# Kernel optimization log

Hardware: AMD Instinct MI355X
Metric: run time of the kernel (lower is better)

## Reference

```python
"""One layer of a hybrid decoder trunk (Hymba-style parallel head groups) with adaLN conditioning.

Layer (macaron, pre-RMSNorm, adaLN-modulated by per-sequence vector c):
  x = x + 1/2 * g1 * SwiGLU_1(mod(rms(x), s1, a1))
  x = x + g2 * W_out( concat[ StickBreakingAttn(q,k,v) , B * conv3(C * u) ] ),  [q,k,v,B,C,u] = mod(rms(x), s2, a2) @ W_in
  x = x + 1/2 * g3 * SwiGLU_2(mod(rms(x), s3, a3))
where mod(h, shift, scale) = h * (1 + scale) + shift and (shift, scale, gate) x 3 = silu(c) @ W_ada + b_ada.

Inputs:  x (BATCH, SEQ, D_MODEL), c (BATCH, D_MODEL), per-layer weights stacked on a leading DEPTH axis.
Output:  (BATCH, SEQ, D_MODEL).
"""
import math
import jax, jax.numpy as jnp
from jax import lax
import numpy as np

D_MODEL = 2048
BATCH = 2
SEQ = 4096
DEPTH = 1

HEAD_DIM = 128
ATTN_WIDTH = D_MODEL // 2
N_ATTN_HEADS = ATTN_WIDTH // HEAD_DIM
CONV_WIDTH = D_MODEL - ATTN_WIDTH
CONV_K = 3
IN_WIDTH = 3 * ATTN_WIDTH + 3 * CONV_WIDTH
D_FF = ((8 * D_MODEL // 3 + 255) // 256) * 256
N_MOD = 9
Q_BLOCK = 128
FFN_RES = 0.5
EPS = 1e-6


def rms_norm(h):
    hf = h.astype(jnp.float32)
    hf = hf * lax.rsqrt(jnp.mean(hf * hf, axis=-1, keepdims=True) + EPS)
    return hf.astype(h.dtype)


def rms_norm_gain(h, gain):
    return rms_norm(h) * gain


def modulate(h, shift, scale):
    return h * (1.0 + scale[:, None, :]) + shift[:, None, :]


def swiglu(h, w_gu, w_down):
    gate, up = jnp.split(h @ w_gu, 2, axis=-1)
    return (jax.nn.silu(gate) * up) @ w_down


def stick_breaking_attention(q, k, v):
    """q,k,v (B,H,S,Dh). Strictly causal stick-breaking attention.
    A[t,s] = sigmoid(z_ts) * prod_{s<j<t} (1 - sigmoid(z_tj)), z = q.k / sqrt(Dh), s < t.
    Swept over 128-query blocks; block b reads only keys [0, (b+1)*128)."""
    seq = q.shape[2]
    inv_sqrt_d = 1.0 / math.sqrt(q.shape[-1])
    qf = q.astype(jnp.float32)
    kf = k.astype(jnp.float32)
    outs = []
    for b in range(seq // Q_BLOCK):
        t0, t1 = b * Q_BLOCK, (b + 1) * Q_BLOCK
        z = jnp.einsum('bhtd,bhsd->bhts', qf[:, :, t0:t1], kf[:, :, :t1]) * inv_sqrt_d
        t_idx = t0 + jnp.arange(Q_BLOCK)[:, None]
        s_idx = jnp.arange(t1)[None, :]
        causal = s_idx < t_idx
        log_fail = jnp.where(causal, jax.nn.log_sigmoid(-z), 0.0)
        log_tail = lax.cumsum(log_fail, axis=3, reverse=True) - log_fail
        a = jnp.where(causal, jnp.exp(jax.nn.log_sigmoid(z) + log_tail), 0.0)
        outs.append(jnp.einsum('bhts,bhsd->bhtd', a.astype(v.dtype), v[:, :, :t1]))
    return jnp.concatenate(outs, axis=2)


def causal_short_conv(u, w):
    """Depthwise causal conv over positions. u (B,S,C), w (K,C): y[t] = sum_k w[k] * u[t-K+1+k]."""
    ch = u.shape[-1]
    return lax.conv_general_dilated(
        u, w[:, None, :], window_strides=(1,), padding=[(CONV_K - 1, 0)],
        dimension_numbers=('NWC', 'WIO', 'NWC'), feature_group_count=ch)


def hybrid_mixer(h, w_in, q_norm_w, k_norm_w, conv_w, w_out):
    bsz, seq, _ = h.shape
    proj = h @ w_in
    offs = np.cumsum([ATTN_WIDTH, ATTN_WIDTH, ATTN_WIDTH, CONV_WIDTH, CONV_WIDTH])
    q, k, v, gate_b, gate_c, u = jnp.split(proj, list(offs), axis=-1)
    def heads(t):
        return t.reshape(bsz, seq, N_ATTN_HEADS, HEAD_DIM)
    q = rms_norm_gain(heads(q), q_norm_w).transpose(0, 2, 1, 3)
    k = rms_norm_gain(heads(k), k_norm_w).transpose(0, 2, 1, 3)
    v = heads(v).transpose(0, 2, 1, 3)
    attn = stick_breaking_attention(q, k, v).transpose(0, 2, 1, 3).reshape(bsz, seq, ATTN_WIDTH)
    conv = gate_b * causal_short_conv(gate_c * u, conv_w)
    return jnp.concatenate([attn, conv], axis=-1) @ w_out


def setup_inputs(seed: int = 0) -> dict:
    key = jax.random.key(seed)
    ks = jax.random.split(key, 13)
    f32 = jnp.float32
    def nrm(k, shape, scale):
        return jax.random.normal(k, shape, f32) * scale
    return {
        "x": nrm(ks[0], (BATCH, SEQ, D_MODEL), 1.0),
        "c": nrm(ks[1], (BATCH, D_MODEL), 1.0),
        "w_ada": nrm(ks[2], (DEPTH, D_MODEL, N_MOD * D_MODEL), 0.5 * D_MODEL ** -0.5),
        "b_ada": nrm(ks[3], (DEPTH, N_MOD * D_MODEL), 0.02),
        "w1_gu": nrm(ks[4], (DEPTH, D_MODEL, 2 * D_FF), D_MODEL ** -0.5),
        "w1_down": nrm(ks[5], (DEPTH, D_FF, D_MODEL), D_FF ** -0.5),
        "w_in": nrm(ks[6], (DEPTH, D_MODEL, IN_WIDTH), D_MODEL ** -0.5),
        "q_norm_w": 1.0 + nrm(ks[7], (DEPTH, HEAD_DIM), 0.02),
        "k_norm_w": 1.0 + nrm(ks[8], (DEPTH, HEAD_DIM), 0.02),
        "conv_w": nrm(ks[9], (DEPTH, CONV_K, CONV_WIDTH), CONV_K ** -0.5),
        "w_out": nrm(ks[10], (DEPTH, D_MODEL, D_MODEL), D_MODEL ** -0.5),
        "w2_gu": nrm(ks[11], (DEPTH, D_MODEL, 2 * D_FF), D_MODEL ** -0.5),
        "w2_down": nrm(ks[12], (DEPTH, D_FF, D_MODEL), D_FF ** -0.5),
    }


def reference(x, c, w_ada, b_ada, w1_gu, w1_down, w_in, q_norm_w, k_norm_w,
              conv_w, w_out, w2_gu, w2_down):
    c_act = jax.nn.silu(c)
    for l in range(DEPTH):
        mod = c_act @ w_ada[l] + b_ada[l]
        (sh1, sc1, g1, sh2, sc2, g2, sh3, sc3, g3) = jnp.split(mod, N_MOD, axis=-1)
        h = modulate(rms_norm(x), sh1, sc1)
        x = x + FFN_RES * g1[:, None, :] * swiglu(h, w1_gu[l], w1_down[l])
        h = modulate(rms_norm(x), sh2, sc2)
        x = x + g2[:, None, :] * hybrid_mixer(h, w_in[l], q_norm_w[l], k_norm_w[l], conv_w[l], w_out[l])
        h = modulate(rms_norm(x), sh3, sc3)
        x = x + FFN_RES * g3[:, None, :] * swiglu(h, w2_gu[l], w2_down[l])
    return x
```

## Files before the change

kernel.hip:

```cpp
#include <hip/hip_runtime.h>
#include <hip/hip_cooperative_groups.h>
#include <cstdio>
#include <cstdint>
namespace cg = cooperative_groups;
#ifndef MK_COOP
#define MK_COOP 1
#endif
namespace pg8 {
#define PG8_LAS __attribute__((address_space(3)))
typedef unsigned short bf16_t;
typedef short bf16x8 __attribute__((ext_vector_type(8)));
typedef float f32x4 __attribute__((ext_vector_type(4)));
typedef unsigned u32x4 __attribute__((ext_vector_type(4)));
constexpr int BM = 256, BK = 64, HALF = 128, HTB = HALF * BK * 2  , STAGE_BYTES = 8 * HTB, NXCD = 8, WGM = 8;

__host__ __device__ __forceinline__ int lds_byte(int r, int c) { const int st = (r >> 4) * 2 + (c >> 5), rr = r & 15, cc = c & 31, ob = rr * 64 + cc * 2; return st * 1024 + (ob ^ (((ob >> 9) & 1) << 5)); }
__host__ __device__ __forceinline__ void stage_rc(int b, int& R, int& C) { const int st = b / 1024, sb = b % 1024, swz = sb ^ (((sb >> 9) & 1) << 5); R = (st >> 1) * 16 + swz / 64; C = (st & 1) * 32 + (swz % 64) / 2; }
__host__ __device__ __forceinline__ int perm32(int rho) { const int n = rho >> 4, i = rho & 15; return 8 * (i >> 2) + 4 * n + (i & 3); }

struct Unit { int pm, pn; };
struct Gemm { const bf16_t* A; const bf16_t* Bt; int M, N, K; };

struct StaticOrder {
    int nM, nN, nwg, G, c;
    __host__ __device__ void init(int M, int N, int G_, int c_) { nM = M / BM; nN = N / BM; nwg = nM * nN; G = G_; c = c_; }
    __host__ __device__ bool next(int i, Unit& u) const {
        const long L = (long)i * G + c; if (L >= nwg) return false;
        int wgid = (int)L; { const int q = nwg / NXCD, r = nwg % NXCD, xcd = wgid % NXCD, off = wgid / NXCD; wgid = (xcd < r ? xcd * (q + 1) : r * (q + 1) + (xcd - r) * q) + off; }
        const int nig = WGM * nN, gid = wgid / nig, fm = gid * WGM, gsz = (nM - fm) < WGM ? (nM - fm) : WGM;
        u.pm = fm + ((wgid % nig) % gsz); u.pn = (wgid % nig) / gsz; return true;
    }
    __device__ __forceinline__ void a_ready(const Unit&) const {}
    __device__ __forceinline__ void done(const Unit&) const {}
};

__device__ __forceinline__ unsigned cvt_pk_bf16(float lo, float hi) { unsigned r; asm volatile("v_cvt_pk_bf16_f32 %0, %1, %2" : "=v"(r) : "v"(lo), "v"(hi)); return r; }
typedef float f32x2 __attribute__((ext_vector_type(2)));
template <class Epi, class Sched, bool ALIGN_EPI = false, bool SP2 = false>
__device__ __forceinline__ void gemm_phase(PG8_LAS unsigned char* lds, const Gemm g, const Sched& S, const Epi& E) {
    const int tid = threadIdx.x, wid = __builtin_amdgcn_readfirstlane(tid >> 6), lane = tid & 63, wr = wid >> 2, wc = wid & 3, fr = lane & 15, fq = lane >> 4;
    const int K = g.K, nt = K / BK;
    unsigned voffA[2], voffB[2];
#pragma unroll
    for (int i = 0; i < 2; ++i) { int R, C; stage_rc(tid * 16 + i * 8192, R, C); const int Rb = Epi::PERM ? ((R & ~31) + perm32(R & 31)) : R;
        voffA[i] = (unsigned)(R * K + C) * 2u; voffB[i] = (unsigned)(Rb * K + C) * 2u; }
    const size_t kstep = (size_t)(BK * 2);
    const size_t hstep = (size_t)HALF * K * 2;
    const size_t tstep = 2 * hstep;
    const unsigned ldsw = (unsigned)wid * 1024u;
    const int aoff = lds_byte(wr * 64 + fr, fq * 8), boff = lds_byte(wc * 32 + fr, fq * 8);
#define PG8_SA(b, h) (((b) * 2 + (h)) * HTB)
#define PG8_SB(b, h) ((4 + (b) * 2 + (h)) * HTB)
#define PG8_STAGE(bufoff, gbase, voff) do { _Pragma("unroll") for (int _i = 0; _i < 2; ++_i) \
        __builtin_amdgcn_global_load_lds((const unsigned*)((const char*)(gbase) + (voff)[_i]), (PG8_LAS unsigned*)(lds + (bufoff) + ldsw + _i * 8192), 16, 0, 0); } while (0)
#define PG8_LDA(dst, b, h) do { _Pragma("unroll") for (int m = 0; m < 4; ++m) _Pragma("unroll") for (int k = 0; k < 2; ++k) dst[m][k] = *(const PG8_LAS bf16x8*)(lds + PG8_SA(b, h) + aoff + m * 2048 + k * 1024); } while (0)
#define PG8_LDB(dst, b, h) do { _Pragma("unroll") for (int n = 0; n < 2; ++n) _Pragma("unroll") for (int k = 0; k < 2; ++k) dst[n][k] = *(const PG8_LAS bf16x8*)(lds + PG8_SB(b, h) + boff + n * 2048 + k * 1024); } while (0)
#define PG8_MMA(ai, bj, At, Bt) do { __builtin_amdgcn_s_setprio(1); _Pragma("unroll") for (int m = 0; m < 4; ++m) _Pragma("unroll") for (int n = 0; n < 2; ++n) _Pragma("unroll") for (int k = 0; k < 2; ++k) \
        acc[ai][bj][m][n] = __builtin_amdgcn_mfma_f32_16x16x32_bf16(Bt[n][k], At[m][k], acc[ai][bj][m][n], 0, 0, 0); __builtin_amdgcn_s_setprio(0); } while (0)
#define PG8_WAIT_V(n) asm volatile("s_waitcnt vmcnt(" #n ")" ::: "memory")
#define PG8_WAIT_L(n) asm volatile("s_waitcnt lgkmcnt(" #n ")" ::: "memory")
#define PG8_BAR __builtin_amdgcn_s_barrier()
#define PG8_SCHED __builtin_amdgcn_sched_barrier(0)
    Unit cur, nxt; int ui = 0;
    if (!S.next(0, cur)) return;
    f32x4 acc[2][2][4][2];
#pragma unroll
    for (int a = 0; a < 2; ++a)
#pragma unroll
        for (int b = 0; b < 2; ++b)
#pragma unroll
            for (int m = 0; m < 4; ++m)
#pragma unroll
                for (int n = 0; n < 2; ++n) acc[a][b][m][n] = (f32x4){0.f, 0.f, 0.f, 0.f};
    bf16x8 At[4][2], B0[2][2], B1[2][2];
    const char* cA = (const char*)g.A + (size_t)cur.pm * tstep; const char* cB = (const char*)g.Bt + (size_t)cur.pn * tstep;
    S.a_ready(cur);
    if constexpr (SP2) {
        PG8_STAGE(PG8_SB(0, 0), cB, voffB); PG8_STAGE(PG8_SB(0, 1), cB + hstep, voffB); PG8_STAGE(PG8_SA(0, 0), cA, voffA); PG8_STAGE(PG8_SA(0, 1), cA + hstep, voffA);
        if (wr == 1) PG8_BAR;
        PG8_WAIT_V(2); PG8_BAR;
        PG8_STAGE(PG8_SB(1, 0), cB + kstep, voffB); PG8_STAGE(PG8_SA(1, 0), cA + kstep, voffA); PG8_STAGE(PG8_SB(1, 1), cB + hstep + kstep, voffB);
        PG8_WAIT_V(6); PG8_BAR;
    } else {
        PG8_STAGE(PG8_SB(0, 0), cB, voffB); PG8_STAGE(PG8_SA(0, 0), cA, voffA); PG8_STAGE(PG8_SB(0, 1), cB + hstep, voffB); PG8_STAGE(PG8_SA(0, 1), cA + hstep, voffA);
        if (wr == 1) PG8_BAR;
        PG8_WAIT_V(4); PG8_BAR;
        PG8_STAGE(PG8_SB(1, 0), cB + kstep, voffB); PG8_STAGE(PG8_SA(1, 0), cA + kstep, voffA); PG8_STAGE(PG8_SB(1, 1), cB + hstep + kstep, voffB);
        PG8_WAIT_V(6); PG8_BAR;
    }
    for (;;) {
        const bool has_next = S.next(ui + 1, nxt);
        const char* nA = has_next ? (const char*)g.A + (size_t)nxt.pm * tstep : cA; const char* nB = has_next ? (const char*)g.Bt + (size_t)nxt.pn * tstep : cB;
        for (int t = 0; t < nt; t += 2) {
            const bool last = (t == nt - 2);
            const char* a1 = cA + (size_t)(t + 1) * kstep;
            const char* a2 = last ? nA : cA + (size_t)(t + 2) * kstep; const char* b2 = last ? nB : cB + (size_t)(t + 2) * kstep;
            const char* a3 = a2 + kstep; const char* b3 = b2 + kstep;
            if (last && has_next) S.a_ready(nxt);
            if constexpr (SP2) {
            PG8_LDB(B0, 0, 0); PG8_LDB(B1, 0, 1); PG8_SCHED; PG8_LDA(At, 0, 0); PG8_STAGE(PG8_SA(1, 1), a1 + hstep, voffA);
            PG8_WAIT_V(8); PG8_WAIT_L(0); PG8_BAR; PG8_MMA(0, 0, At, B0); PG8_MMA(0, 1, At, B1); PG8_BAR; PG8_SCHED;
            PG8_LDA(At, 0, 1); PG8_STAGE(PG8_SB(0, 0), b2, voffB); PG8_STAGE(PG8_SB(0, 1), b2 + hstep, voffB); PG8_STAGE(PG8_SA(0, 0), a2, voffA);
            PG8_WAIT_V(8); PG8_WAIT_L(0); PG8_BAR; PG8_MMA(1, 0, At, B0); PG8_MMA(1, 1, At, B1); PG8_BAR; PG8_SCHED;
            PG8_LDB(B0, 1, 0); PG8_LDB(B1, 1, 1); PG8_SCHED; PG8_LDA(At, 1, 0); PG8_STAGE(PG8_SA(0, 1), a2 + hstep, voffA);
            PG8_WAIT_V(8); PG8_WAIT_L(0); PG8_BAR; PG8_MMA(0, 0, At, B0); PG8_MMA(0, 1, At, B1); PG8_BAR; PG8_SCHED;
            PG8_LDA(At, 1, 1); PG8_STAGE(PG8_SB(1, 0), b3, voffB); PG8_STAGE(PG8_SB(1, 1), b3 + hstep, voffB); PG8_STAGE(PG8_SA(1, 0), a3, voffA);
            PG8_WAIT_V(8); PG8_WAIT_L(0); PG8_BAR; PG8_MMA(1, 0, At, B0); PG8_MMA(1, 1, At, B1); PG8_BAR; PG8_SCHED;
            } else {
            PG8_LDB(B0, 0, 0); PG8_SCHED; PG8_LDA(At, 0, 0); PG8_STAGE(PG8_SA(1, 1), a1 + hstep, voffA);
            PG8_WAIT_L(8); PG8_BAR; PG8_WAIT_L(0); PG8_MMA(0, 0, At, B0); PG8_BAR; PG8_SCHED;
            PG8_LDB(B1, 0, 1); PG8_STAGE(PG8_SB(0, 0), b2, voffB);
            PG8_BAR; PG8_WAIT_L(0); PG8_MMA(0, 1, At, B1); PG8_BAR;
            PG8_LDA(At, 0, 1); PG8_STAGE(PG8_SA(0, 0), a2, voffA);
            PG8_BAR; PG8_WAIT_L(0); PG8_MMA(1, 0, At, B0); PG8_BAR; PG8_SCHED;
            PG8_STAGE(PG8_SB(0, 1), b2 + hstep, voffB);
            PG8_WAIT_V(6); PG8_BAR; PG8_MMA(1, 1, At, B1); PG8_BAR;
            PG8_LDB(B0, 1, 0); PG8_SCHED; PG8_LDA(At, 1, 0); PG8_STAGE(PG8_SA(0, 1), a2 + hstep, voffA);
            PG8_WAIT_L(8); PG8_BAR; PG8_WAIT_L(0); PG8_MMA(0, 0, At, B0); PG8_BAR; PG8_SCHED;
            PG8_LDB(B1, 1, 1); PG8_STAGE(PG8_SB(1, 0), b3, voffB);
            PG8_BAR; PG8_WAIT_L(0); PG8_MMA(0, 1, At, B1); PG8_BAR;
            PG8_LDA(At, 1, 1); PG8_STAGE(PG8_SA(1, 0), a3, voffA);
            PG8_BAR; PG8_WAIT_L(0); PG8_MMA(1, 0, At, B0); PG8_BAR; PG8_SCHED;
            PG8_STAGE(PG8_SB(1, 1), b3 + hstep, voffB);
            PG8_WAIT_V(6); PG8_BAR; PG8_MMA(1, 1, At, B1); PG8_BAR;
            }
        }
        if constexpr (ALIGN_EPI) { if (wr == 0) PG8_BAR; }
        if constexpr (!Epi::AFTER_DRAIN) { E(acc, cur, wr, wc, fr, fq); S.done(cur); }
        if (!has_next) break;
#pragma unroll
        for (int a = 0; a < 2; ++a)
#pragma unroll
            for (int b = 0; b < 2; ++b)
#pragma unroll
                for (int m = 0; m < 4; ++m)
#pragma unroll
                    for (int n = 0; n < 2; ++n) acc[a][b][m][n] = (f32x4){0.f, 0.f, 0.f, 0.f};
        cur = nxt; cA = nA; cB = nB; ++ui;
        if constexpr (ALIGN_EPI) { if (wr == 1) PG8_BAR; }
    }
    PG8_WAIT_V(0);
    if constexpr (!ALIGN_EPI) { if (wr == 0) PG8_BAR; }
    PG8_BAR;
    if constexpr (Epi::AFTER_DRAIN) { E.fused(acc, cur, wr, wc, fr, fq, lds, wid, lane); S.done(cur); }
#undef PG8_SA
#undef PG8_SB
#undef PG8_STAGE
#undef PG8_LDA
#undef PG8_LDB
#undef PG8_MMA
#undef PG8_WAIT_V
#undef PG8_WAIT_L
#undef PG8_BAR
#undef PG8_SCHED
}
}

constexpr int BATCH = 2, SEQ = 4096, D = 2048, M = BATCH * SEQ, FF = 5632, NIN = 6144, NHEAD = 8, HD = 128, NMOD = 9;
constexpr int NWAVES = 8;
constexpr float EPS = 1e-6f;
constexpr float LOG2E = 1.4426950408889634f;
constexpr float QSCALE = 0.08838834764831845f * LOG2E;
constexpr size_t MiB = 1u << 20;
constexpr size_t WS_MOD = 0, MOD_BYTES = (size_t)BATCH * NMOD * D * 4;
constexpr size_t WS_W1GU = 1 * MiB, WS_W1D = 45 * MiB, WS_WIN = 67 * MiB, WS_WOUT = 91 * MiB, WS_W2GU = 99 * MiB, WS_W2D = 143 * MiB;
constexpr size_t WS_H = 165 * MiB, WS_BIG = 197 * MiB, WS_X1 = 293 * MiB, WS_AI = 357 * MiB, WS_QN = 389 * MiB, WS_KN = 405 * MiB, WS_VT = 421 * MiB, WS_END = 437 * MiB;
constexpr int LDS_BYTES = 147456, LDSCTL_OFF = 131072;
constexpr size_t WS_CTL = 256 * 1024, CTL_ZERO_BYTES = 512 * 1024;
constexpr int N_PHASES = 12;

#define LAS __attribute__((address_space(3)))
typedef unsigned short bf16_t;
typedef float f32x4 __attribute__((ext_vector_type(4)));
typedef float f32x16 __attribute__((ext_vector_type(16)));
typedef unsigned u32x4 __attribute__((ext_vector_type(4)));
typedef short bf16x8 __attribute__((ext_vector_type(8)));
typedef float f32x2_t __attribute__((ext_vector_type(2)));
typedef __bf16 bf16x2_t __attribute__((ext_vector_type(2)));
#define LDS_WAIT() asm volatile("s_waitcnt lgkmcnt(0)" ::: "memory")
__device__ __forceinline__ unsigned pk2(float lo, float hi) { f32x2_t v = {lo, hi}; bf16x2_t b = __builtin_convertvector(v, bf16x2_t); return __builtin_bit_cast(unsigned, b); }
__device__ __forceinline__ float bflo(unsigned u) { return __uint_as_float(u << 16); }
__device__ __forceinline__ float bfhi(unsigned u) { return __uint_as_float(u & 0xffff0000u); }
__device__ __forceinline__ float wave_sum(float v) {
#pragma unroll
    for (int o = 1; o < 64; o <<= 1) v += __shfl_xor(v, o);
    return v;
}
__device__ __forceinline__ float silu_f(float v) { return v * __builtin_amdgcn_rcpf(1.0f + __builtin_amdgcn_exp2f(-v * LOG2E)); }

namespace pg8 {
struct EpiStore {
    static constexpr bool PERM = true, AFTER_DRAIN = false;
    bf16_t* O; int ldc;
    __device__ __forceinline__ void operator()(const f32x4 (&acc)[2][2][4][2], const Unit& u, int wr, int wc, int fr, int fq) const {
        const int row0 = u.pm * BM + wr * 64 + fr, col0 = u.pn * BM + wc * 32 + 8 * fq;
#pragma unroll
        for (int ai = 0; ai < 2; ++ai)
#pragma unroll
            for (int m = 0; m < 4; ++m) { bf16_t* rowp = O + (size_t)(row0 + ai * HALF + m * 16) * ldc + col0;
#pragma unroll
                for (int bj = 0; bj < 2; ++bj) { const f32x4 v0 = acc[ai][bj][m][0], v1 = acc[ai][bj][m][1];
                    u32x4 w; w.x = ::pk2(v0[0], v0[1]); w.y = ::pk2(v0[2], v0[3]); w.z = ::pk2(v1[0], v1[1]); w.w = ::pk2(v1[2], v1[3]);
                    *(u32x4*)(rowp + bj * HALF) = w; } }
    }
};
struct EpiSwiglu {
    static constexpr bool PERM = true, AFTER_DRAIN = false;
    bf16_t* O; int ldc;
    __device__ __forceinline__ void operator()(const f32x4 (&acc)[2][2][4][2], const Unit& u, int wr, int wc, int fr, int fq) const {
        const int row0 = u.pm * BM + wr * 64 + fr, col0 = u.pn * HALF + wc * 32 + 8 * fq;
#pragma unroll
        for (int ai = 0; ai < 2; ++ai)
#pragma unroll
            for (int m = 0; m < 4; ++m) { bf16_t* rowp = O + (size_t)(row0 + ai * HALF + m * 16) * ldc + col0;
                float r[8];
#pragma unroll
                for (int n = 0; n < 2; ++n)
#pragma unroll
                    for (int e = 0; e < 4; ++e) { const float g = acc[ai][0][m][n][e], up = acc[ai][1][m][n][e]; r[4 * n + e] = ::silu_f(g) * up; }
                u32x4 w; w.x = ::pk2(r[0], r[1]); w.y = ::pk2(r[2], r[3]); w.z = ::pk2(r[4], r[5]); w.w = ::pk2(r[6], r[7]);
                *(u32x4*)rowp = w; }
    }
};
struct EpiResid {
    static constexpr bool PERM = false, AFTER_DRAIN = false;
    const float* base; float* out; const float* gate; float scale;
    __device__ __forceinline__ void operator()(const f32x4 (&acc)[2][2][4][2], const Unit& u, int wr, int wc, int fr, int fq) const {
        const int row0 = u.pm * BM + wr * 64 + fr, col0 = u.pn * BM + wc * 32 + 4 * fq;
        const float* gp = gate + (size_t)((u.pm * BM) / SEQ) * (NMOD * D) + col0;
        f32x4 gv[2][2];
#pragma unroll
        for (int bj = 0; bj < 2; ++bj)
#pragma unroll
            for (int n = 0; n < 2; ++n) gv[bj][n] = *(const f32x4*)(gp + bj * HALF + n * 16) * scale;
#pragma unroll
        for (int ai = 0; ai < 2; ++ai)
#pragma unroll
            for (int m = 0; m < 4; ++m) { const size_t off = (size_t)(row0 + ai * HALF + m * 16) * D + col0;
#pragma unroll
                for (int bj = 0; bj < 2; ++bj)
#pragma unroll
                    for (int n = 0; n < 2; ++n) { const f32x4 bs = *(const f32x4*)(base + off + bj * HALF + n * 16);
                        *(f32x4*)(out + off + bj * HALF + n * 16) = bs + gv[bj][n] * acc[ai][bj][m][n]; } }
    }
};
}

struct Ctx {
    LAS unsigned char* lds; int tid, lane, wave, gw, NGW;
};

__device__ __forceinline__ void tr_item_f32(const float* __restrict__ src, int N, int k0, int n0, bf16_t* __restrict__ dst, size_t dpitch, size_t drow0, LAS unsigned* T, int lane) {
    const int nq = lane & 15, kr = lane >> 4;
    const float* s = src + (size_t)(k0 + 2 * kr) * N + n0 + 4 * nq;
    f32x4 a[8], b[8];
#pragma unroll
    for (int it = 0; it < 8; ++it) { a[it] = __builtin_nontemporal_load((const f32x4*)(s + (size_t)(8 * it) * N)); b[it] = __builtin_nontemporal_load((const f32x4*)(s + (size_t)(8 * it + 1) * N)); }
#pragma unroll
    for (int it = 0; it < 8; ++it) { const int kp = it * 4 + kr;
#pragma unroll
        for (int j = 0; j < 4; ++j) T[(4 * nq + j) * 33 + kp] = pk2(a[it][j], b[it][j]); }
    LDS_WAIT();
    const int c = lane & 7, nn = lane >> 3;
#pragma unroll
    for (int jj = 0; jj < 8; ++jj) { const int n = nn + 8 * jj; const LAS unsigned* p = T + n * 33 + 4 * c;
        u32x4 o; o.x = p[0]; o.y = p[1]; o.z = p[2]; o.w = p[3];
        *(u32x4*)(dst + (drow0 + n) * dpitch + k0 + 8 * c) = o; }
    LDS_WAIT();
}
__device__ __forceinline__ void tr_item_bf16(const bf16_t* __restrict__ src, size_t spitch, bf16_t* __restrict__ dst, size_t dpitch, LAS unsigned* T, int lane) {
    const int dq = lane & 7, kr = lane >> 3;
    const bf16_t* s = src + (size_t)(2 * kr) * spitch + 8 * dq;
    u32x4 a[4], b[4];
#pragma unroll
    for (int it = 0; it < 4; ++it) { a[it] = *(const u32x4*)(s + (size_t)(16 * it) * spitch); b[it] = *(const u32x4*)(s + (size_t)(16 * it + 1) * spitch); }
#pragma unroll
    for (int it = 0; it < 4; ++it) { const int kp = it * 8 + kr;
#pragma unroll
        for (int j = 0; j < 4; ++j) { const unsigned x = a[it][j], y = b[it][j];
            T[(8 * dq + 2 * j) * 33 + kp] = (x & 0xffffu) | (y << 16);
            T[(8 * dq + 2 * j + 1) * 33 + kp] = (x >> 16) | (y & 0xffff0000u); } }
    LDS_WAIT();
    const int c = lane & 7, nn = lane >> 3;
#pragma unroll
    for (int jj = 0; jj < 8; ++jj) { const int n = nn + 8 * jj; const LAS unsigned* p = T + n * 33 + 4 * c;
        u32x4 o; o.x = p[0]; o.y = p[1]; o.z = p[2]; o.w = p[3];
        *(u32x4*)(dst + (size_t)n * dpitch + 8 * c) = o; }
    LDS_WAIT();
}

__device__ __forceinline__ void tr_weight_item(const float* W, int K, int N, bf16_t* WT, bool gu, int item, LAS unsigned* T, int lane) {
    const int nblk = N / 64, kb = item / nblk, nb = item % nblk, n0 = nb * 64;
    size_t drow0 = n0;
    if (gu) { const int half = (n0 >= FF) ? 1 : 0, j = n0 - half * FF; drow0 = (size_t)(j >> 7) * 256 + half * 128 + (j & 127); }
    tr_item_f32(W, N, kb * 64, n0, WT, (size_t)K, drow0, T, lane);
}

__device__ __forceinline__ void adaln_item(const float* __restrict__ c, const float* __restrict__ w_ada, const float* __restrict__ b_ada, float* mod, int item, int lane) {
    constexpr int NC = NMOD * D;
    const int cb = item % (NC / 256), kc = item / (NC / 256), k0 = kc * 32, n0 = cb * 256 + 4 * lane;
    float s0 = 0.f, s1 = 0.f;
    if (lane < 32) { s0 = silu_f(c[k0 + lane]); s1 = silu_f(c[D + k0 + lane]); }
    f32x4 a0 = {0.f, 0.f, 0.f, 0.f}, a1 = {0.f, 0.f, 0.f, 0.f};
    const float* wp = w_ada + (size_t)k0 * NC + n0;
#pragma unroll 8
    for (int kk = 0; kk < 32; ++kk) { const f32x4 w = __builtin_nontemporal_load((const f32x4*)(wp + (size_t)kk * NC)); const float c0 = __shfl(s0, kk), c1 = __shfl(s1, kk); a0 += w * c0; a1 += w * c1; }
    if (kc == 0) { const f32x4 bv = *(const f32x4*)(b_ada + n0); a0 += bv; a1 += bv; }
#pragma unroll
    for (int e = 0; e < 4; ++e) { unsafeAtomicAdd(mod + n0 + e, a0[e]); unsafeAtomicAdd(mod + NC + n0 + e, a1[e]); }
}

__device__ __forceinline__ void norm_phase(const Ctx& C, const float* __restrict__ X, const float* __restrict__ mod, int mi, bf16_t* __restrict__ H) {
    for (int m = C.gw; m < M; m += C.NGW) {
        const float* xr = X + (size_t)m * D + 8 * C.lane;
        f32x4 v[4][2]; float ss = 0.f;
#pragma unroll
        for (int j = 0; j < 4; ++j) { v[j][0] = *(const f32x4*)(xr + 512 * j); v[j][1] = *(const f32x4*)(xr + 512 * j + 4);
            ss += (v[j][0][0] * v[j][0][0] + v[j][0][1] * v[j][0][1]) + (v[j][0][2] * v[j][0][2] + v[j][0][3] * v[j][0][3]);
            ss += (v[j][1][0] * v[j][1][0] + v[j][1][1] * v[j][1][1]) + (v[j][1][2] * v[j][1][2] + v[j][1][3] * v[j][1][3]); }
        const float rstd = __builtin_amdgcn_rsqf(wave_sum(ss) * (1.0f / D) + EPS);
        const float* sh = mod + (size_t)(m / SEQ) * (NMOD * D) + (size_t)(3 * mi) * D + 8 * C.lane; const float* sc = sh + D;
        bf16_t* hr = H + (size_t)m * D + 8 * C.lane;
#pragma unroll
        for (int j = 0; j < 4; ++j) { f32x4 r0 = v[j][0] * rstd * (*(const f32x4*)(sc + 512 * j) + 1.0f) + *(const f32x4*)(sh + 512 * j);
            f32x4 r1 = v[j][1] * rstd * (*(const f32x4*)(sc + 512 * j + 4) + 1.0f) + *(const f32x4*)(sh + 512 * j + 4);
            u32x4 w; w.x = pk2(r0[0], r0[1]); w.y = pk2(r0[2], r0[3]); w.z = pk2(r1[0], r1[1]); w.w = pk2(r1[2], r1[3]);
            *(u32x4*)(hr + 512 * j) = w; }
    }
}

__device__ __forceinline__ void prepass_phase(const Ctx& C, const bf16_t* __restrict__ PROJ, const float* __restrict__ qw, const float* __restrict__ kw, const float* __restrict__ convw,
                                              bf16_t* __restrict__ Qn, bf16_t* __restrict__ Kn, bf16_t* __restrict__ Vt, bf16_t* __restrict__ AI) {
    LAS unsigned* T = (LAS unsigned*)(C.lds + C.wave * 16384);
    constexpr int I_ROW = M, I_VT = BATCH * NHEAD * (SEQ / 64) * 2, I_CONV = BATCH * (SEQ / 8) * 2;
    for (int it = C.gw; it < I_ROW + I_VT + I_CONV; it += C.NGW) {
        if (it < I_ROW) {
            const int m = it, b = m / SEQ, s = m % SEQ, lane = C.lane;
            const bf16_t* p = PROJ + (size_t)m * NIN + 32 * lane;
            u32x4 x[4]; float f[32]; float ss = 0.f;
#pragma unroll
            for (int j = 0; j < 4; ++j) x[j] = *(const u32x4*)(p + 8 * j);
#pragma unroll
            for (int j = 0; j < 4; ++j)
#pragma unroll
                for (int e = 0; e < 4; ++e) { f[8 * j + 2 * e] = bflo(x[j][e]); f[8 * j + 2 * e + 1] = bfhi(x[j][e]); }
#pragma unroll
            for (int e = 0; e < 32; ++e) ss += f[e] * f[e];
            ss += __shfl_xor(ss, 1); ss += __shfl_xor(ss, 2);
            const int head = lane >> 2, d0 = (lane & 3) * 32; const bool isq = head < 8;
            const float rs = __builtin_amdgcn_rsqf(ss * (1.0f / HD) + EPS) * (isq ? QSCALE : 1.0f);
            const float* g = (isq ? qw : kw) + d0;
            bf16_t* o = (isq ? Qn : Kn) + (((size_t)b * NHEAD + (head & 7)) * SEQ + s) * HD + d0;
#pragma unroll
            for (int j = 0; j < 4; ++j) { const f32x4 g0 = *(const f32x4*)(g + 8 * j), g1 = *(const f32x4*)(g + 8 * j + 4);
                u32x4 w; w.x = pk2(f[8 * j] * rs * g0[0], f[8 * j + 1] * rs * g0[1]); w.y = pk2(f[8 * j + 2] * rs * g0[2], f[8 * j + 3] * rs * g0[3]);
                w.z = pk2(f[8 * j + 4] * rs * g1[0], f[8 * j + 5] * rs * g1[1]); w.w = pk2(f[8 * j + 6] * rs * g1[2], f[8 * j + 7] * rs * g1[3]);
                *(u32x4*)(o + 8 * j) = w; }
        } else if (it < I_ROW + I_VT) {
            const int r = it - I_ROW, dh = r & 1, sb = (r >> 1) % (SEQ / 64), bh = (r >> 1) / (SEQ / 64), b = bh / NHEAD, hh = bh % NHEAD;
            const bf16_t* src = PROJ + ((size_t)b * SEQ + sb * 64) * NIN + 2048 + hh * HD + dh * 64;
            bf16_t* dst = Vt + ((size_t)bh * HD + dh * 64) * SEQ + sb * 64;
            tr_item_bf16(src, NIN, dst, SEQ, T, C.lane);
        } else {
            const int r = it - I_ROW - I_VT, half = r & 1, tb = (r >> 1) % (SEQ / 8), b = (r >> 1) / (SEQ / 8), t0 = tb * 8, ch = half * 512 + 8 * C.lane;
            float w0[8], w1[8], w2[8];
#pragma unroll
            for (int e = 0; e < 8; ++e) { w0[e] = convw[ch + e]; w1[e] = convw[1024 + ch + e]; w2[e] = convw[2048 + ch + e]; }
            const bf16_t* p = PROJ + ((size_t)b * SEQ + t0) * NIN + ch;
            u32x4 gb[8], gc[10], uu[10];
#pragma unroll
            for (int i = 0; i < 10; ++i) { if (t0 + i - 2 >= 0) { gc[i] = *(const u32x4*)(p + (ptrdiff_t)(i - 2) * NIN + 4096); uu[i] = *(const u32x4*)(p + (ptrdiff_t)(i - 2) * NIN + 5120); }
                else { gc[i] = (u32x4){0u, 0u, 0u, 0u}; uu[i] = (u32x4){0u, 0u, 0u, 0u}; } }
#pragma unroll
            for (int i = 0; i < 8; ++i) gb[i] = *(const u32x4*)(p + (size_t)i * NIN + 3072);
            float c1[8], c2[8];
#pragma unroll
            for (int i = 0; i < 10; ++i) { float cu[8];
#pragma unroll
                for (int e = 0; e < 4; ++e) { cu[2 * e] = bflo(gc[i][e]) * bflo(uu[i][e]); cu[2 * e + 1] = bfhi(gc[i][e]) * bfhi(uu[i][e]); }
                if (i >= 2) { float y[8];
#pragma unroll
                    for (int e = 0; e < 4; ++e) { y[2 * e] = bflo(gb[i - 2][e]) * (w0[2 * e] * c2[2 * e] + w1[2 * e] * c1[2 * e] + w2[2 * e] * cu[2 * e]);
                        y[2 * e + 1] = bfhi(gb[i - 2][e]) * (w0[2 * e + 1] * c2[2 * e + 1] + w1[2 * e + 1] * c1[2 * e + 1] + w2[2 * e + 1] * cu[2 * e + 1]); }
                    u32x4 w; w.x = pk2(y[0], y[1]); w.y = pk2(y[2], y[3]); w.z = pk2(y[4], y[5]); w.w = pk2(y[6], y[7]);
                    *(u32x4*)(AI + ((size_t)b * SEQ + t0 + i - 2) * D + 1024 + ch) = w; }
#pragma unroll
                for (int e = 0; e < 8; ++e) { c2[e] = (i >= 1) ? c1[e] : 0.f; c1[e] = cu[e]; } }
        }
    }
}

#define MFMA32(a, b, c) __builtin_amdgcn_mfma_f32_32x32x16_bf16((a), (b), (c), 0, 0, 0)
constexpr int KPITCH = 272, VPITCH = 144, LDS_KT = 0, LDS_VT = 64 * KPITCH, LDS_FLAG = LDS_VT + 128 * VPITCH;
__device__ __forceinline__ void attn_unit(const Ctx& C, int bh, int qb, const bf16_t* __restrict__ Qn, const bf16_t* __restrict__ Kn, const bf16_t* __restrict__ Vt, bf16_t* __restrict__ AI) {
    const int lane = C.lane, r = lane & 31, h = lane >> 5, tid = C.tid;
    const int t0 = qb * 256 + C.wave * 32, t = t0 + r;
    bf16x8 qf[8];
    { const bf16_t* Qw = Qn + ((size_t)bh * SEQ + t) * HD + 8 * h;
#pragma unroll
      for (int c = 0; c < 8; ++c) qf[c] = *(const bf16x8*)(Qw + 16 * c); }
    f32x16 o[4];
#pragma unroll
    for (int db = 0; db < 4; ++db)
#pragma unroll
        for (int i = 0; i < 16; ++i) o[db][i] = 0.f;
    float R = 0.f;
    const int jlast = qb * 4 + 3, jw = t0 >> 6;
    const int ii = (r & 3) + 4 * (r >> 3), kvm = 16 * (ii >> 3) + 8 * ((r >> 2) & 1) + (ii & 7);
    const LAS unsigned char* Kl = C.lds + LDS_KT + kvm * KPITCH + h * 16;
    const LAS unsigned char* Vl = C.lds + LDS_VT + r * VPITCH + h * 16;
    const bf16_t* Kg = Kn + (size_t)bh * SEQ * HD; const bf16_t* Vg = Vt + (size_t)bh * HD * SEQ;
    u32x4 kreg[2], vreg[2];
#define ATT_PREFETCH(j) do { _Pragma("unroll") for (int i_ = 0; i_ < 2; ++i_) { const int p_ = tid + 512 * i_; \
        kreg[i_] = *(const u32x4*)(Kg + (size_t)(j) * 64 * HD + (size_t)p_ * 8); \
        vreg[i_] = *(const u32x4*)(Vg + (size_t)(p_ >> 3) * SEQ + (j) * 64 + (p_ & 7) * 8); } } while (0)
    ATT_PREFETCH(jlast);
    LAS unsigned* wflag = (LAS unsigned*)(C.lds + LDS_FLAG);
    if (lane == 0) wflag[C.wave] = 0u;
    for (int j = jlast; j >= 0; --j) {
        __syncthreads();
        { const u32x4 f0 = *(const LAS u32x4*)wflag, f1 = *(const LAS u32x4*)(wflag + 4); if ((f0.x & f0.y & f0.z & f0.w & f1.x & f1.y & f1.z & f1.w) != 0u) break; }
#pragma unroll
        for (int i_ = 0; i_ < 2; ++i_) { const int p_ = tid + 512 * i_;
            *(LAS u32x4*)(C.lds + LDS_KT + (p_ >> 4) * KPITCH + (p_ & 15) * 16) = kreg[i_];
            *(LAS u32x4*)(C.lds + LDS_VT + (p_ >> 3) * VPITCH + (p_ & 7) * 16) = vreg[i_]; }
        __syncthreads();
        if (j > 0) ATT_PREFETCH(j - 1);
        if (j <= jw) {
            f32x16 p0, p1;
#pragma unroll
            for (int i = 0; i < 16; ++i) { p0[i] = 0.f; p1[i] = 0.f; }
#pragma unroll
            for (int c = 0; c < 8; ++c) { const bf16x8 k0 = *(const LAS bf16x8*)(Kl + c * 32), k1 = *(const LAS bf16x8*)(Kl + 32 * KPITCH + c * 32);
                p0 = MFMA32(k0, qf[c], p0); p1 = MFMA32(k1, qf[c], p1); }
            const bool diag = (j == jw);
            const int kvb = 64 * j + 8 * h;
            float lf0[16], lf1[16];
#pragma unroll
            for (int i = 0; i < 16; ++i) {
                const int kv = kvb + 16 * (i >> 3) + (i & 7);
                { const float z = p0[i]; float l = -(fmaxf(z, 0.f) + __builtin_amdgcn_logf(1.0f + __builtin_amdgcn_exp2f(-fabsf(z)))); if (diag && kv >= t) l = 0.f; lf0[i] = l; }
                { const float z = p1[i]; float l = -(fmaxf(z, 0.f) + __builtin_amdgcn_logf(1.0f + __builtin_amdgcn_exp2f(-fabsf(z)))); if (diag && kv + 32 >= t) l = 0.f; lf1[i] = l; }
            }
            float gs[4], og[4];
            gs[0] = ((lf0[0] + lf0[1]) + (lf0[2] + lf0[3])) + ((lf0[4] + lf0[5]) + (lf0[6] + lf0[7]));
            gs[1] = ((lf0[8] + lf0[9]) + (lf0[10] + lf0[11])) + ((lf0[12] + lf0[13]) + (lf0[14] + lf0[15]));
            gs[2] = ((lf1[0] + lf1[1]) + (lf1[2] + lf1[3])) + ((lf1[4] + lf1[5]) + (lf1[6] + lf1[7]));
            gs[3] = ((lf1[8] + lf1[9]) + (lf1[10] + lf1[11])) + ((lf1[12] + lf1[13]) + (lf1[14] + lf1[15]));
#pragma unroll
            for (int g = 0; g < 4; ++g) og[g] = __shfl_xor(gs[g], 32);
            float off[4]; float run = R;
#pragma unroll
            for (int g = 3; g >= 0; --g) { off[g] = run + (h == 0 ? og[g] : 0.f); run += gs[g] + og[g]; }
            R = run;
            { const bool dead = __builtin_amdgcn_ballot_w64(!(R < -160.0f)) == 0ull; if (lane == 0) wflag[C.wave] = dead ? 1u : 0u; }
#pragma unroll
            for (int g = 0; g < 2; ++g) { float c = off[g];
#pragma unroll
                for (int e = 7; e >= 0; --e) { const int i = 8 * g + e; c += lf0[i]; const int kv = kvb + 16 * g + e; float a = __builtin_amdgcn_exp2f(p0[i] + c); if (diag && kv >= t) a = 0.f; p0[i] = a; } }
#pragma unroll
            for (int g = 0; g < 2; ++g) { float c = off[2 + g];
#pragma unroll
                for (int e = 7; e >= 0; --e) { const int i = 8 * g + e; c += lf1[i]; const int kv = kvb + 32 + 16 * g + e; float a = __builtin_amdgcn_exp2f(p1[i] + c); if (diag && kv >= t) a = 0.f; p1[i] = a; } }
            bf16x8 pa[4];
            { u32x4 w;
              w.x = pk2(p0[0], p0[1]); w.y = pk2(p0[2], p0[3]); w.z = pk2(p0[4], p0[5]); w.w = pk2(p0[6], p0[7]); pa[0] = __builtin_bit_cast(bf16x8, w);
              w.x = pk2(p0[8], p0[9]); w.y = pk2(p0[10], p0[11]); w.z = pk2(p0[12], p0[13]); w.w = pk2(p0[14], p0[15]); pa[1] = __builtin_bit_cast(bf16x8, w);
              w.x = pk2(p1[0], p1[1]); w.y = pk2(p1[2], p1[3]); w.z = pk2(p1[4], p1[5]); w.w = pk2(p1[6], p1[7]); pa[2] = __builtin_bit_cast(bf16x8, w);
              w.x = pk2(p1[8], p1[9]); w.y = pk2(p1[10], p1[11]); w.z = pk2(p1[12], p1[13]); w.w = pk2(p1[14], p1[15]); pa[3] = __builtin_bit_cast(bf16x8, w); }
#pragma unroll
            for (int db = 0; db < 4; ++db)
#pragma unroll
                for (int s = 0; s < 4; ++s) { const bf16x8 vf = *(const LAS bf16x8*)(Vl + db * 32 * VPITCH + s * 32); o[db] = MFMA32(pa[s], vf, o[db]); }
        }
    }
#undef ATT_PREFETCH
    const int b = bh / NHEAD, hh = bh % NHEAD;
#pragma unroll
    for (int i = 0; i < 16; ++i) { const int q = (i & 3) + 8 * (i >> 2) + 4 * h; bf16_t* op = AI + ((size_t)b * SEQ + t0 + q) * D + hh * HD + r;
#pragma unroll
        for (int db = 0; db < 4; ++db) op[32 * db] = (bf16_t)(pk2(o[db][i], 0.f) & 0xffffu); }
    __syncthreads();
}

#define XB_TMO      128
#define XB_XCNT(j)  (256  + 64 * (j))
#define XB_XSUB(j)  (1280 + 64 * (j))
#define XB_XGEN(j)  (2304 + 64 * (j))
#define XB_TOP      3328
#define XB_TOPGEN   3392
#define XCD_BAR_WORDS 3456
#define XB_SPIN_CAP (1u << 18)

__device__ __forceinline__ unsigned xb_ld(unsigned* p)              { return __hip_atomic_load(p, __ATOMIC_RELAXED, __HIP_MEMORY_SCOPE_AGENT); }
__device__ __forceinline__ unsigned xb_add(unsigned* p, unsigned v) { return __hip_atomic_fetch_add(p, v, __ATOMIC_RELAXED, __HIP_MEMORY_SCOPE_AGENT); }
__device__ __forceinline__ unsigned xb_xcc_id() { return (unsigned)__builtin_amdgcn_s_getreg((3 << 11) | 20) & 0xFu; }
#define XB_SPIN(cond, bar) do { unsigned _sp = 0; while (cond) { __builtin_amdgcn_s_sleep(1); \
    if ((++_sp & 255u) == 0u) { if (xb_ld(&(bar)[XB_TMO])) break; if (_sp > XB_SPIN_CAP) { atomicAdd(&(bar)[XB_TMO], 1u); break; } } } } while (0)

struct XcdBarrier {
    unsigned* bar; unsigned x;
    volatile LAS unsigned* st;
};

__device__ __forceinline__ XcdBarrier xcd_barrier_post(unsigned* bar, volatile LAS unsigned* st) {
    XcdBarrier b; b.bar = bar; b.x = xb_xcc_id(); b.st = st;
    if (threadIdx.x == 0) (void)xb_add(&bar[XB_XCNT(b.x)], 1u);
    return b;
}
__device__ __forceinline__ void xcd_barrier_complete(unsigned* bar, unsigned x, unsigned& nloc, unsigned& nx) {
    const unsigned G = gridDim.x * gridDim.y * gridDim.z;
    unsigned sum, cnt, mine, sp = 0u;
    for (;;) {
        sum = 0u; cnt = 0u; mine = 0u;
#pragma unroll
        for (unsigned j = 0; j < 16; ++j) { const unsigned c = xb_ld(&bar[XB_XCNT(j)]); sum += c; cnt += (c > 0u) ? 1u : 0u; mine = (j == x) ? c : mine; }
        if (sum == G) break;
        __builtin_amdgcn_s_sleep(1);
        if ((++sp & 255u) == 0u) { if (xb_ld(&bar[XB_TMO])) break; if (sp > XB_SPIN_CAP) { atomicAdd(&bar[XB_TMO], 1u); break; } }
    }
    nloc = mine > 0u ? mine : 1u; nx = cnt > 0u ? cnt : 1u;
}

__device__ __forceinline__ void xcd_barrier(const XcdBarrier& b) {
    asm volatile("s_waitcnt vmcnt(0)" ::: "memory");
    __syncthreads();
    if (threadIdx.x == 0) {
        unsigned* bar = b.bar;
        __builtin_amdgcn_s_waitcnt(0);
        unsigned nloc = b.st[0], nx = b.st[1];
        if (nloc == 0u) { xcd_barrier_complete(bar, b.x, nloc, nx); b.st[0] = nloc; b.st[1] = nx; }
        const unsigned old = xb_add(&bar[XB_XSUB(b.x)], 1u);
        const unsigned gen = old / nloc;
        if (old + 1u == (gen + 1u) * nloc) {
            __builtin_amdgcn_fence(__ATOMIC_RELEASE, "agent");
            asm volatile("s_waitcnt vmcnt(0)" ::: "memory");
            const unsigned og = xb_add(&bar[XB_TOP], 1u);
            const unsigned tg = og / nx;
            if (og + 1u == (tg + 1u) * nx) xb_add(&bar[XB_TOPGEN], 1u);
            else XB_SPIN(xb_ld(&bar[XB_TOPGEN]) == tg, bar);
            __builtin_amdgcn_fence(__ATOMIC_ACQUIRE, "agent");
            xb_add(&bar[XB_XGEN(b.x)], 1u);
            asm volatile("s_waitcnt vmcnt(0)" ::: "memory");
        } else {
            XB_SPIN(xb_ld(&bar[XB_XGEN(b.x)]) == gen, bar);
            __builtin_amdgcn_fence(__ATOMIC_ACQUIRE, "agent");
            asm volatile("s_waitcnt vmcnt(0)" ::: "memory");
        }
    }
    __syncthreads();
}

struct Args { const float* in[13]; float* out; unsigned char* ws; int ph_lo, ph_hi; };
static_assert(sizeof(Args) == 128, "Args has no padding");

__global__ void __launch_bounds__(NWAVES * 64, 2) mk_fwd(Args args) {
    extern __shared__ __attribute__((aligned(16))) unsigned char lds_raw[];
    Ctx C; C.lds = (LAS unsigned char*)lds_raw; C.tid = threadIdx.x; C.lane = C.tid & 63; C.wave = __builtin_amdgcn_readfirstlane(C.tid >> 6);
    C.gw = blockIdx.x * NWAVES + C.wave; C.NGW = gridDim.x * NWAVES;
    const int G = gridDim.x, bx = blockIdx.x;
    unsigned char* ws = args.ws;
    const float* x = args.in[0]; const float* cvec = args.in[1]; const float* w_ada = args.in[2]; const float* b_ada = args.in[3];
    const float* w1_gu = args.in[4]; const float* w1_down = args.in[5]; const float* w_in = args.in[6]; const float* qnw = args.in[7]; const float* knw = args.in[8];
    const float* conv_w = args.in[9]; const float* w_out = args.in[10]; const float* w2_gu = args.in[11]; const float* w2_down = args.in[12];
    float* mod = (float*)(ws + WS_MOD);
    bf16_t* W1GU = (bf16_t*)(ws + WS_W1GU); bf16_t* W1D = (bf16_t*)(ws + WS_W1D); bf16_t* WIN = (bf16_t*)(ws + WS_WIN); bf16_t* WOUT = (bf16_t*)(ws + WS_WOUT);
    bf16_t* W2GU = (bf16_t*)(ws + WS_W2GU); bf16_t* W2D = (bf16_t*)(ws + WS_W2D);
    bf16_t* H = (bf16_t*)(ws + WS_H); bf16_t* BIG = (bf16_t*)(ws + WS_BIG); float* X1 = (float*)(ws + WS_X1); bf16_t* AI = (bf16_t*)(ws + WS_AI);
    bf16_t* Qn = (bf16_t*)(ws + WS_QN); bf16_t* Kn = (bf16_t*)(ws + WS_KN); bf16_t* Vt = (bf16_t*)(ws + WS_VT);
    float* out = args.out;
    const int lo = args.ph_lo, hi = args.ph_hi;
    if (C.tid < 64) ((LAS unsigned*)(C.lds + LDSCTL_OFF))[C.tid] = 0u;
    __syncthreads();
    XcdBarrier bar = xcd_barrier_post((unsigned*)(ws + WS_CTL), (volatile LAS unsigned*)(C.lds + LDSCTL_OFF + 32));
#ifndef PROBE_REP
#define PROBE_REP -1
#endif
#define NREP(k) ((k) == PROBE_REP ? 2 : 1)
#define IN(k) (lo <= (k) && (k) < hi)
#define SEAM(k) do { if (IN(k) && IN((k) + 1)) { if ((k) == 0) cg::this_grid().sync(); else xcd_barrier(bar); } } while (0)

    if (IN(0)) {
        LAS unsigned* T = (LAS unsigned*)(C.lds + C.wave * 16384);
        constexpr int I_ADA = (D / 32) * (NMOD * D / 256);
        constexpr int I_GU = (D / 64) * (2 * FF / 64), I_DN = (FF / 64) * (D / 64), I_IN = (D / 64) * (NIN / 64), I_OUT = (D / 64) * (D / 64);
        constexpr int NITEMS = I_ADA + 2 * I_GU + 2 * I_DN + I_IN + I_OUT;
        for (int rep = 0; rep < NREP(0); ++rep)
        for (int it = C.gw + (rep ? ((I_ADA + C.NGW - 1) / C.NGW) * C.NGW : 0); it < NITEMS; it += C.NGW) {
            int r = it;
            if (r < I_ADA) { adaln_item(cvec, w_ada, b_ada, mod, r, C.lane); continue; } r -= I_ADA;
            if (r < I_GU) { tr_weight_item(w1_gu, D, 2 * FF, W1GU, true, r, T, C.lane); continue; } r -= I_GU;
            if (r < I_DN) { tr_weight_item(w1_down, FF, D, W1D, false, r, T, C.lane); continue; } r -= I_DN;
            if (r < I_IN) { tr_weight_item(w_in, D, NIN, WIN, false, r, T, C.lane); continue; } r -= I_IN;
            if (r < I_OUT) { tr_weight_item(w_out, D, D, WOUT, false, r, T, C.lane); continue; } r -= I_OUT;
            if (r < I_GU) { tr_weight_item(w2_gu, D, 2 * FF, W2GU, true, r, T, C.lane); continue; } r -= I_GU;
            tr_weight_item(w2_down, FF, D, W2D, false, r, T, C.lane);
        }
    }
    SEAM(0);
    if (IN(1)) for (int rep = 0; rep < NREP(1); ++rep) norm_phase(C, x, mod, 0, H);
    SEAM(1);
#ifdef PROBE_SYNC
    for (int q_ = 0; q_ < PROBE_SYNC; ++q_) cg::this_grid().sync();
#endif
    if (IN(2)) _Pragma("unroll") for (int rep = 0; rep < NREP(2); ++rep) { pg8::Gemm g{H, W1GU, M, 2 * FF, D}; pg8::StaticOrder S; S.init(M, 2 * FF, G, bx); pg8::EpiSwiglu E{BIG, FF};
        pg8::gemm_phase<pg8::EpiSwiglu, pg8::StaticOrder, true, true>(C.lds, g, S, E); }
    SEAM(2);
    if (IN(3)) for (int rep = 0; rep < NREP(3); ++rep) { pg8::Gemm g{BIG, W1D, M, D, FF}; pg8::StaticOrder S; S.init(M, D, G, bx); pg8::EpiResid E{x, X1, mod + 2 * D, 0.5f};
        pg8::gemm_phase<pg8::EpiResid, pg8::StaticOrder, true, true>(C.lds, g, S, E); }
    SEAM(3);
    if (IN(4)) norm_phase(C, X1, mod, 1, H);
    SEAM(4);
    if (IN(5)) for (int rep = 0; rep < NREP(5); ++rep) { pg8::Gemm g{H, WIN, M, NIN, D}; pg8::StaticOrder S; S.init(M, NIN, G, bx); pg8::EpiStore E{BIG, NIN};
        pg8::gemm_phase<pg8::EpiStore, pg8::StaticOrder, true, true>(C.lds, g, S, E); }
    SEAM(5);
    if (IN(6)) for (int rep = 0; rep < NREP(6); ++rep) prepass_phase(C, BIG, qnw, knw, conv_w, Qn, Kn, Vt, AI);
    SEAM(6);
    if (IN(7)) for (int rep = 0; rep < NREP(7); ++rep) { for (int u = bx; u < BATCH * NHEAD * (SEQ / 256); u += G) { const int uu = BATCH * NHEAD * (SEQ / 256) - 1 - u; attn_unit(C, uu % (BATCH * NHEAD), uu / (BATCH * NHEAD), Qn, Kn, Vt, AI); } }
    SEAM(7);
    if (IN(8)) for (int rep = 0; rep < NREP(8); ++rep) { pg8::Gemm g{AI, WOUT, M, D, D}; pg8::StaticOrder S; S.init(M, D, G, bx); pg8::EpiResid E{X1, out, mod + 5 * D, 1.0f};
        pg8::gemm_phase<pg8::EpiResid, pg8::StaticOrder, true, true>(C.lds, g, S, E); }
    SEAM(8);
    if (IN(9)) norm_phase(C, out, mod, 2, H);
    SEAM(9);
    if (IN(10)) { pg8::Gemm g{H, W2GU, M, 2 * FF, D}; pg8::StaticOrder S; S.init(M, 2 * FF, G, bx); pg8::EpiSwiglu E{BIG, FF};
        pg8::gemm_phase<pg8::EpiSwiglu, pg8::StaticOrder, true, true>(C.lds, g, S, E); }
    SEAM(10);
    if (IN(11)) { pg8::Gemm g{BIG, W2D, M, D, FF}; pg8::StaticOrder S; S.init(M, D, G, bx); pg8::EpiResid E{out, out, mod + 8 * D, 0.5f};
        pg8::gemm_phase<pg8::EpiResid, pg8::StaticOrder, true, true>(C.lds, g, S, E); }
#undef IN
#undef SEAM
}

extern "C" void kernel_launch(void* const* d_in, const int* in_sizes, int n_in, void* d_out, int out_size, void* d_ws, size_t ws_size, hipStream_t stream) {
    static int grid = 0;
    if (grid == 0) {
        if (n_in != 13 || in_sizes[0] != M * D || out_size != M * D || ws_size < WS_END) { fprintf(stderr, "kernel_launch: unexpected shapes (n_in %d, in0 %d, out %d, ws %zu)\n", n_in, n_in > 0 ? in_sizes[0] : -1, out_size, ws_size); grid = -1; return; }
        int dev = 0, cus = 0, per_cu = 0;
        if (hipGetDevice(&dev) != hipSuccess || hipDeviceGetAttribute(&cus, hipDeviceAttributeMultiprocessorCount, dev) != hipSuccess) { grid = -1; return; }
        if (hipFuncSetAttribute((const void*)mk_fwd, hipFuncAttributeMaxDynamicSharedMemorySize, LDS_BYTES) != hipSuccess) { fprintf(stderr, "kernel_launch: hipFuncSetAttribute failed\n"); grid = -1; return; }
        if (hipOccupancyMaxActiveBlocksPerMultiprocessor(&per_cu, (const void*)mk_fwd, NWAVES * 64, LDS_BYTES) != hipSuccess || per_cu < 1) { fprintf(stderr, "kernel_launch: occupancy query says %d\n", per_cu); per_cu = 1; }
        (void)hipGetLastError();
        grid = cus * per_cu;
    }
    if (grid < 0) return;
    (void)hipMemsetAsync((char*)d_ws + WS_MOD, 0, CTL_ZERO_BYTES, stream);
    Args a{};
    for (int i = 0; i < 13; ++i) a.in[i] = (const float*)d_in[i];
    a.out = (float*)d_out; a.ws = (unsigned char*)d_ws;
#if MK_COOP
    a.ph_lo = 0; a.ph_hi = N_PHASES;
    void* kargs[] = {&a};
    hipError_t e = hipLaunchCooperativeKernel((const void*)mk_fwd, dim3(grid), dim3(NWAVES * 64), kargs, LDS_BYTES, stream);
    if (e != hipSuccess) fprintf(stderr, "cooperative launch failed: %s (grid %d)\n", hipGetErrorString(e), grid);
#else
    for (int p = 0; p < N_PHASES; ++p) { a.ph_lo = p; a.ph_hi = p + 1; hipLaunchKernelGGL(mk_fwd, dim3(grid), dim3(NWAVES * 64), LDS_BYTES, stream, a); }
#endif
}
```

Measured before the change: 1.455 ms.

## Defer remaining weight transposes into idle CUs of the first FFN GEMM

Phase 0 now only computes the adaLN modulation and transposes w1_gu. The other weight transposes move into phase 2 and run on the blocks that get fewer GEMM tiles in the last round, so they fill the tail imbalance of the first SwiGLU GEMM. The grid-wide sync at seam 0 is replaced with the lighter XCD barrier, and a probe mask and unroll pragmas are added for timing experiments. The risk is that the transpose work in those blocks lengthens the critical path of phase 2 if the tail slack is smaller than the transpose cost.

```diff
diff --git a/kernel.hip b/kernel.hip
--- a/kernel.hip
+++ b/kernel.hip
@@ -572,53 +572,61 @@
     const int lo = args.ph_lo, hi = args.ph_hi;
     if (C.tid < 64) ((LAS unsigned*)(C.lds + LDSCTL_OFF))[C.tid] = 0u;
     __syncthreads();
+    if (args.ph_hi > N_PHASES) cg::this_grid().sync();
     XcdBarrier bar = xcd_barrier_post((unsigned*)(ws + WS_CTL), (volatile LAS unsigned*)(C.lds + LDSCTL_OFF + 32));
 #ifndef PROBE_REP
 #define PROBE_REP -1
 #endif
-#define NREP(k) ((k) == PROBE_REP ? 2 : 1)
+#ifndef PROBE_MASK
+#define PROBE_MASK 0
+#endif
+#define NREP(k) (((k) == PROBE_REP || ((PROBE_MASK >> (k)) & 1)) ? 2 : 1)
 #define IN(k) (lo <= (k) && (k) < hi)
-#define SEAM(k) do { if (IN(k) && IN((k) + 1)) { if ((k) == 0) cg::this_grid().sync(); else xcd_barrier(bar); } } while (0)
-
+#define SEAM(k) do { if (IN(k) && IN((k) + 1)) { xcd_barrier(bar); } } while (0)
+
+    constexpr int I_GU = (D / 64) * (2 * FF / 64), I_DN = (FF / 64) * (D / 64), I_IN = (D / 64) * (NIN / 64), I_OUT = (D / 64) * (D / 64);
+#define TR_REST_ITEM(r_) do { int r = (r_); \
+        if (r < I_DN) { tr_weight_item(w1_down, FF, D, W1D, false, r, T, C.lane); break; } r -= I_DN; \
+        if (r < I_IN) { tr_weight_item(w_in, D, NIN, WIN, false, r, T, C.lane); break; } r -= I_IN; \
+        if (r < I_OUT) { tr_weight_item(w_out, D, D, WOUT, false, r, T, C.lane); break; } r -= I_OUT; \
+        if (r < I_GU) { tr_weight_item(w2_gu, D, 2 * FF, W2GU, true, r, T, C.lane); break; } r -= I_GU; \
+        tr_weight_item(w2_down, FF, D, W2D, false, r, T, C.lane); } while (0)
+    constexpr int I_REST = 2 * I_DN + I_IN + I_OUT + I_GU;
     if (IN(0)) {
         LAS unsigned* T = (LAS unsigned*)(C.lds + C.wave * 16384);
         constexpr int I_ADA = (D / 32) * (NMOD * D / 256);
-        constexpr int I_GU = (D / 64) * (2 * FF / 64), I_DN = (FF / 64) * (D / 64), I_IN = (D / 64) * (NIN / 64), I_OUT = (D / 64) * (D / 64);
-        constexpr int NITEMS = I_ADA + 2 * I_GU + 2 * I_DN + I_IN + I_OUT;
-        for (int rep = 0; rep < NREP(0); ++rep)
-        for (int it = C.gw + (rep ? ((I_ADA + C.NGW - 1) / C.NGW) * C.NGW : 0); it < NITEMS; it += C.NGW) {
-            int r = it;
-            if (r < I_ADA) { adaln_item(cvec, w_ada, b_ada, mod, r, C.lane); continue; } r -= I_ADA;
-            if (r < I_GU) { tr_weight_item(w1_gu, D, 2 * FF, W1GU, true, r, T, C.lane); continue; } r -= I_GU;
-            if (r < I_DN) { tr_weight_item(w1_down, FF, D, W1D, false, r, T, C.lane); continue; } r -= I_DN;
-            if (r < I_IN) { tr_weight_item(w_in, D, NIN, WIN, false, r, T, C.lane); continue; } r -= I_IN;
-            if (r < I_OUT) { tr_weight_item(w_out, D, D, WOUT, false, r, T, C.lane); continue; } r -= I_OUT;
-            if (r < I_GU) { tr_weight_item(w2_gu, D, 2 * FF, W2GU, true, r, T, C.lane); continue; } r -= I_GU;
-            tr_weight_item(w2_down, FF, D, W2D, false, r, T, C.lane);
+        for (int it = C.gw; it < I_ADA + I_GU; it += C.NGW) {
+            if (it < I_ADA) adaln_item(cvec, w_ada, b_ada, mod, it, C.lane);
+            else tr_weight_item(w1_gu, D, 2 * FF, W1GU, true, it - I_ADA, T, C.lane);
         }
+        if (!IN(2)) for (int it = C.gw; it < I_REST; it += C.NGW) TR_REST_ITEM(it);
     }
     SEAM(0);
     if (IN(1)) for (int rep = 0; rep < NREP(1); ++rep) norm_phase(C, x, mod, 0, H);
     SEAM(1);
 #ifdef PROBE_SYNC
-    for (int q_ = 0; q_ < PROBE_SYNC; ++q_) cg::this_grid().sync();
+    for (int q_ = 0; q_ < PROBE_SYNC; ++q_) xcd_barrier(bar);
 #endif
-    if (IN(2)) _Pragma("unroll") for (int rep = 0; rep < NREP(2); ++rep) { pg8::Gemm g{H, W1GU, M, 2 * FF, D}; pg8::StaticOrder S; S.init(M, 2 * FF, G, bx); pg8::EpiSwiglu E{BIG, FF};
-        pg8::gemm_phase<pg8::EpiSwiglu, pg8::StaticOrder, true, true>(C.lds, g, S, E); }
+    if (IN(2)) { pg8::Gemm g{H, W1GU, M, 2 * FF, D}; pg8::StaticOrder S; S.init(M, 2 * FF, G, bx); pg8::EpiSwiglu E{BIG, FF};
+        pg8::gemm_phase<pg8::EpiSwiglu, pg8::StaticOrder, true, true>(C.lds, g, S, E);
+        const int nun = (M / 256) * (2 * FF / 256), rounds = (nun + G - 1) / G, nshort = rounds * G - nun, first_short = G - nshort;
+        if (IN(0)) { if (nshort > 0) { if (bx >= first_short) { LAS unsigned* T = (LAS unsigned*)(C.lds + C.wave * 16384);
+                    for (int it = (bx - first_short) * NWAVES + C.wave; it < I_REST; it += nshort * NWAVES) TR_REST_ITEM(it); } }
+            else { LAS unsigned* T = (LAS unsigned*)(C.lds + C.wave * 16384); for (int it = C.gw; it < I_REST; it += C.NGW) TR_REST_ITEM(it); } } }
     SEAM(2);
-    if (IN(3)) for (int rep = 0; rep < NREP(3); ++rep) { pg8::Gemm g{BIG, W1D, M, D, FF}; pg8::StaticOrder S; S.init(M, D, G, bx); pg8::EpiResid E{x, X1, mod + 2 * D, 0.5f};
+    if (IN(3)) _Pragma("unroll") for (int rep = 0; rep < NREP(3); ++rep) { pg8::Gemm g{BIG, W1D, M, D, FF}; pg8::StaticOrder S; S.init(M, D, G, bx); pg8::EpiResid E{x, X1, mod + 2 * D, 0.5f};
         pg8::gemm_phase<pg8::EpiResid, pg8::StaticOrder, true, true>(C.lds, g, S, E); }
     SEAM(3);
     if (IN(4)) norm_phase(C, X1, mod, 1, H);
     SEAM(4);
-    if (IN(5)) for (int rep = 0; rep < NREP(5); ++rep) { pg8::Gemm g{H, WIN, M, NIN, D}; pg8::StaticOrder S; S.init(M, NIN, G, bx); pg8::EpiStore E{BIG, NIN};
+    if (IN(5)) _Pragma("unroll") for (int rep = 0; rep < NREP(5); ++rep) { pg8::Gemm g{H, WIN, M, NIN, D}; pg8::StaticOrder S; S.init(M, NIN, G, bx); pg8::EpiStore E{BIG, NIN};
         pg8::gemm_phase<pg8::EpiStore, pg8::StaticOrder, true, true>(C.lds, g, S, E); }
     SEAM(5);
     if (IN(6)) for (int rep = 0; rep < NREP(6); ++rep) prepass_phase(C, BIG, qnw, knw, conv_w, Qn, Kn, Vt, AI);
     SEAM(6);
     if (IN(7)) for (int rep = 0; rep < NREP(7); ++rep) { for (int u = bx; u < BATCH * NHEAD * (SEQ / 256); u += G) { const int uu = BATCH * NHEAD * (SEQ / 256) - 1 - u; attn_unit(C, uu % (BATCH * NHEAD), uu / (BATCH * NHEAD), Qn, Kn, Vt, AI); } }
     SEAM(7);
-    if (IN(8)) for (int rep = 0; rep < NREP(8); ++rep) { pg8::Gemm g{AI, WOUT, M, D, D}; pg8::StaticOrder S; S.init(M, D, G, bx); pg8::EpiResid E{X1, out, mod + 5 * D, 1.0f};
+    if (IN(8)) _Pragma("unroll") for (int rep = 0; rep < NREP(8); ++rep) { pg8::Gemm g{AI, WOUT, M, D, D}; pg8::StaticOrder S; S.init(M, D, G, bx); pg8::EpiResid E{X1, out, mod + 5 * D, 1.0f};
         pg8::gemm_phase<pg8::EpiResid, pg8::StaticOrder, true, true>(C.lds, g, S, E); }
     SEAM(8);
     if (IN(9)) norm_phase(C, out, mod, 2, H);
```

Result: faster. 1.395 ms (-4.1%).
